# Kernel optimization log

Hardware: AMD Instinct MI355X
Metric: run time of the kernel (lower is better)

Reference implementation:

```python
import math
import jax
import jax.numpy as jnp
from jax import lax

D_MODEL = 1024
BATCH = 1
SEQ = 16384
DEPTH = 2
DEC_BATCH = 8
DEC_SEQ = 64
PAST_LEN = 4096

CHUNK = 64
Q_BLOCK = 128
EPS = 1e-6
NEG_INF = -1e30

A_HEADS = 8
A_HEAD_DIM = 64
A_VDIM = 2 * A_HEAD_DIM
A_QK = A_HEADS * A_VDIM
A_WIDTH = A_HEADS * A_VDIM

B_HEADS = 8
B_DK = 128
B_DV = 128
B_WIDTH = B_HEADS * B_DV
B_QKV = B_HEADS * (2 * B_DK + B_DV)
GDN_CONV = 4
GDN_CHUNK = CHUNK

D_FF = 2816
FFN_CONV = 3

COL_QA = A_QK
COL_KA = COL_QA + A_QK
COL_VA = COL_KA + A_WIDTH
COL_QKVB = COL_VA + B_QKV
COL_BETA = COL_QKVB + B_HEADS
COL_ALPHA = COL_BETA + B_HEADS
COL_Z = COL_ALPHA + B_WIDTH
COL_GA = COL_Z + D_MODEL
IN_COLS = COL_GA + D_MODEL
COL_SPLITS = (COL_QA, COL_KA, COL_VA, COL_QKVB, COL_BETA, COL_ALPHA, COL_Z, COL_GA)


def rmsnorm(x, g):
    xf = x.astype(jnp.float32)
    y = xf * lax.rsqrt(jnp.mean(xf * xf, axis=-1, keepdims=True) + EPS)
    return (y * g.astype(jnp.float32)).astype(x.dtype)


def l2norm(x):
    xf = x.astype(jnp.float32)
    return xf * lax.rsqrt(jnp.sum(xf * xf, axis=-1, keepdims=True) + EPS)


def lambda_init(layer):
    return 0.8 - 0.6 * math.exp(-0.3 * layer)


def causal_dwconv(x, buf, w, b=None):
    width = w.shape[0]
    t = x.shape[1]
    xp = jnp.concatenate([buf.astype(x.dtype), x], axis=1)
    y = xp[:, 0:t] * w[0]
    for j in range(1, width):
        y = y + xp[:, j:j + t] * w[j]
    if b is not None:
        y = y + b
    return y, xp[:, xp.shape[1] - (width - 1):]


def diff_attention(q, k, v, q_start, lam, lam_init, subln_g):
    bsz, t = q.shape[0], q.shape[1]
    n_keys = k.shape[1]
    qb = min(t, Q_BLOCK)
    nblk = t // qb
    k5 = k.reshape(bsz, n_keys, A_HEADS, 2, A_HEAD_DIM)
    k_pos = jnp.arange(n_keys)
    slopes = 2.0 ** (-8.0 * jnp.arange(1, A_HEADS + 1, dtype=jnp.float32) / A_HEADS)
    scale = A_HEAD_DIM ** -0.5
    qs = q.reshape(bsz, nblk, qb, A_HEADS, 2, A_HEAD_DIM).transpose(1, 0, 2, 3, 4, 5)
    starts = q_start + jnp.arange(nblk) * qb

    def block(args):
        qblk, start = args
        q_pos = start + jnp.arange(qb)
        s = jnp.einsum('bqhmd,bkhmd->bmhqk', qblk, k5).astype(jnp.float32) * scale
        dist = jnp.abs(q_pos[:, None] - k_pos[None, :]).astype(jnp.float32)
        visible = (k_pos[None, :] // CHUNK) <= (q_pos[:, None] // CHUNK)
        s = s - slopes[:, None, None] * dist
        s = jnp.where(visible, s, NEG_INF)
        p = jax.nn.softmax(s, axis=-1)
        p = p[:, 0] - lam * p[:, 1]
        return jnp.einsum('bhqk,bkhe->bqhe', p.astype(v.dtype), v)

    o = lax.map(block, (qs, starts))
    o = o.transpose(1, 0, 2, 3, 4).reshape(bsz, t, A_HEADS, A_VDIM)
    o = rmsnorm(o, subln_g) * (1.0 - lam_init)
    return o.reshape(bsz, t, A_WIDTH)


def gdn_chunk_step(S, inp):
    q, k, v, beta, g = inp
    c = q.shape[2]
    G = jnp.cumsum(g, axis=-1)
    incl = jnp.tril(jnp.ones((c, c), dtype=bool))
    strict = jnp.tril(jnp.ones((c, c), dtype=bool), -1)
    decay = jnp.where(incl, jnp.exp(jnp.where(incl, G[..., :, None] - G[..., None, :], 0.0)), 0.0)
    kb = k * beta[..., None]
    L = jnp.where(strict, jnp.einsum('bhid,bhjd->bhij', kb, k) * decay, 0.0)
    rhs = jnp.concatenate([v * beta[..., None], kb * jnp.exp(G)[..., None]], axis=-1)
    sol = lax.linalg.triangular_solve(L + jnp.eye(c, dtype=jnp.float32), rhs,
                                      left_side=True, lower=True, unit_diagonal=True)
    u, w = sol[..., :B_DV], sol[..., B_DV:]
    v_new = u - jnp.einsum('bhck,bhkv->bhcv', w, S)
    attn = jnp.einsum('bhid,bhjd->bhij', q, k) * decay
    o = (jnp.einsum('bhck,bhkv->bhcv', q * jnp.exp(G)[..., None], S)
         + jnp.einsum('bhij,bhjv->bhiv', attn, v_new))
    g_last = G[..., -1:]
    S_new = (S * jnp.exp(g_last)[..., None]
             + jnp.einsum('bhck,bhcv->bhkv', k * jnp.exp(g_last - G)[..., None], v_new))
    return S_new, o


def gdn_scan(S0, q, k, v, beta, g):
    bsz, t = q.shape[0], q.shape[1]
    c = min(t, GDN_CHUNK)
    n = t // c

    def chunks(a):
        a = a.reshape((bsz, n, c) + a.shape[2:])
        return jnp.swapaxes(jnp.swapaxes(a, 0, 1), 2, 3)

    S, o = lax.scan(gdn_chunk_step, S0, (chunks(q), chunks(k), chunks(v), chunks(beta), chunks(g)))
    o = o.transpose(1, 0, 3, 2, 4).reshape(bsz, t, B_HEADS, B_DV)
    return S, o


def trunk_layer(x, l, k_past, v_past, gdn_state, gdn_buf, ffn_buf, W):
    bsz, t, _ = x.shape
    xn = rmsnorm(x, W['norm_mix_g'][l])
    proj = xn @ W['w_in'][l]
    qa, ka, va, qkv_b, b_raw, a_raw, z, ga, gb = jnp.split(proj, COL_SPLITS, axis=-1)

    qa = qa.reshape(bsz, t, A_HEADS, A_VDIM)
    ka = ka.reshape(bsz, t, A_HEADS, A_VDIM)
    va = va.reshape(bsz, t, A_HEADS, A_VDIM)
    if k_past is None:
        k_all, v_all, past = ka, va, 0
    else:
        k_all = jnp.concatenate([k_past.astype(ka.dtype), ka], axis=1)
        v_all = jnp.concatenate([v_past.astype(va.dtype), va], axis=1)
        past = k_past.shape[1]
    lam0 = lambda_init(l)
    lq1 = W['lambda_q1'][l].astype(jnp.float32)
    lk1 = W['lambda_k1'][l].astype(jnp.float32)
    lq2 = W['lambda_q2'][l].astype(jnp.float32)
    lk2 = W['lambda_k2'][l].astype(jnp.float32)
    lam = jnp.exp(jnp.sum(lq1 * lk1)) - jnp.exp(jnp.sum(lq2 * lk2)) + lam0
    o_a = diff_attention(qa, k_all, v_all, past, lam, lam0, W['subln_g'][l])

    conv_out, new_gdn_buf = causal_dwconv(qkv_b, gdn_buf, W['gdn_conv_w'][l])
    conv_out = jax.nn.silu(conv_out)
    qb_, kb_, vb_ = jnp.split(conv_out, (B_HEADS * B_DK, 2 * B_HEADS * B_DK), axis=-1)
    qb_ = l2norm(qb_.reshape(bsz, t, B_HEADS, B_DK)) * (B_DK ** -0.5)
    kb_ = l2norm(kb_.reshape(bsz, t, B_HEADS, B_DK))
    vb_ = vb_.reshape(bsz, t, B_HEADS, B_DV).astype(jnp.float32)
    beta = jax.nn.sigmoid(b_raw.astype(jnp.float32))
    g = -jnp.exp(W['gdn_a_log'][l].astype(jnp.float32)) * jax.nn.softplus(
        a_raw.astype(jnp.float32) + W['gdn_dt_bias'][l].astype(jnp.float32))
    S_new, o_b = gdn_scan(gdn_state.astype(jnp.float32), qb_, kb_, vb_, beta, g)
    o_b = rmsnorm(o_b, W['gdn_norm_g'][l]) * jax.nn.silu(
        z.reshape(bsz, t, B_HEADS, B_DV).astype(jnp.float32))
    o_b = o_b.astype(x.dtype).reshape(bsz, t, B_WIDTH)

    merged = (jax.nn.sigmoid(ga) * (o_a @ W['w_proj_a'][l])
              + jax.nn.sigmoid(gb) * (o_b @ W['w_proj_b'][l]))
    h = x + merged @ W['w_out'][l]

    hn = rmsnorm(h, W['norm_ffn_g'][l])
    u = hn @ W['w_up'][l]
    u_c, new_ffn_buf = causal_dwconv(u, ffn_buf, W['ffn_conv_w'][l], W['ffn_conv_b'][l])
    gate, val = jnp.split(u_c, 2, axis=-1)
    y = h + (jax.nn.silu(gate) * val) @ W['w_down'][l]
    return y, ka, va, S_new.astype(x.dtype), new_gdn_buf, new_ffn_buf


def setup_inputs(seed: int = 0) -> dict:
    key = jax.random.key(seed)
    ks = jax.random.split(key, 32)
    f32 = jnp.float32

    def nrm(k, shape, scale):
        return jax.random.normal(k, shape, f32) * scale

    dt = jnp.exp(jax.random.uniform(ks[14], (DEPTH, B_HEADS), f32, math.log(1e-3), math.log(1e-1)))
    return {
        'x_prompt': nrm(ks[0], (BATCH, SEQ, D_MODEL), 1.0),
        'x_sample': nrm(ks[1], (DEC_BATCH, DEC_SEQ, D_MODEL), 1.0),
        'cache_k': nrm(ks[2], (DEPTH, DEC_BATCH, PAST_LEN, A_HEADS, A_VDIM), 1.0),
        'cache_v': nrm(ks[3], (DEPTH, DEC_BATCH, PAST_LEN, A_HEADS, A_VDIM), 1.0),
        'state_gdn': nrm(ks[4], (DEPTH, DEC_BATCH, B_HEADS, B_DK, B_DV), 0.1),
        'state_gdn_conv': nrm(ks[5], (DEPTH, DEC_BATCH, GDN_CONV - 1, B_QKV), 1.0),
        'state_ffn_conv': nrm(ks[6], (DEPTH, DEC_BATCH, FFN_CONV - 1, 2 * D_FF), 1.0),
        'norm_mix_g': 1.0 + nrm(ks[7], (DEPTH, D_MODEL), 0.02),
        'w_in': nrm(ks[8], (DEPTH, D_MODEL, IN_COLS), D_MODEL ** -0.5),
        'lambda_q1': nrm(ks[9], (DEPTH, A_HEAD_DIM), 0.1),
        'lambda_k1': nrm(ks[10], (DEPTH, A_HEAD_DIM), 0.1),
        'lambda_q2': nrm(ks[11], (DEPTH, A_HEAD_DIM), 0.1),
        'lambda_k2': nrm(ks[12], (DEPTH, A_HEAD_DIM), 0.1),
        'subln_g': 1.0 + nrm(ks[13], (DEPTH, A_VDIM), 0.02),
        'gdn_conv_w': nrm(ks[15], (DEPTH, GDN_CONV, B_QKV), GDN_CONV ** -0.5),
        'gdn_a_log': jnp.log(jax.random.uniform(ks[16], (DEPTH, B_HEADS), f32, 1.0, 16.0)),
        'gdn_dt_bias': dt + jnp.log(-jnp.expm1(-dt)),
        'gdn_norm_g': 1.0 + nrm(ks[17], (DEPTH, B_DV), 0.02),
        'w_proj_a': nrm(ks[18], (DEPTH, A_WIDTH, D_MODEL), A_WIDTH ** -0.5),
        'w_proj_b': nrm(ks[19], (DEPTH, B_WIDTH, D_MODEL), B_WIDTH ** -0.5),
        'w_out': nrm(ks[20], (DEPTH, D_MODEL, D_MODEL), D_MODEL ** -0.5),
        'norm_ffn_g': 1.0 + nrm(ks[21], (DEPTH, D_MODEL), 0.02),
        'w_up': nrm(ks[22], (DEPTH, D_MODEL, 2 * D_FF), D_MODEL ** -0.5),
        'ffn_conv_w': nrm(ks[23], (DEPTH, FFN_CONV, 2 * D_FF), FFN_CONV ** -0.5),
        'ffn_conv_b': nrm(ks[24], (DEPTH, 2 * D_FF), 0.01),
        'w_down': nrm(ks[25], (DEPTH, D_FF, D_MODEL), D_FF ** -0.5),
        'final_norm_g': 1.0 + nrm(ks[26], (D_MODEL,), 0.02),
    }


def reference(x_prompt, x_sample, cache_k, cache_v, state_gdn, state_gdn_conv, state_ffn_conv,
              norm_mix_g, w_in, lambda_q1, lambda_k1, lambda_q2, lambda_k2, subln_g,
              gdn_conv_w, gdn_a_log, gdn_dt_bias, gdn_norm_g, w_proj_a, w_proj_b, w_out,
              norm_ffn_g, w_up, ffn_conv_w, ffn_conv_b, w_down, final_norm_g):
    W = dict(norm_mix_g=norm_mix_g, w_in=w_in, lambda_q1=lambda_q1, lambda_k1=lambda_k1,
             lambda_q2=lambda_q2, lambda_k2=lambda_k2, subln_g=subln_g, gdn_conv_w=gdn_conv_w,
             gdn_a_log=gdn_a_log, gdn_dt_bias=gdn_dt_bias, gdn_norm_g=gdn_norm_g,
             w_proj_a=w_proj_a, w_proj_b=w_proj_b, w_out=w_out, norm_ffn_g=norm_ffn_g,
             w_up=w_up, ffn_conv_w=ffn_conv_w, ffn_conv_b=ffn_conv_b, w_down=w_down)

    xp = x_prompt
    bp = xp.shape[0]
    kp, vp, sp, gcp, fcp = [], [], [], [], []
    for l in range(DEPTH):
        s0 = jnp.zeros((bp, B_HEADS, B_DK, B_DV), jnp.float32)
        gbuf0 = jnp.zeros((bp, GDN_CONV - 1, B_QKV), xp.dtype)
        fbuf0 = jnp.zeros((bp, FFN_CONV - 1, 2 * D_FF), xp.dtype)
        xp, k_new, v_new, s_new, gc_new, fc_new = trunk_layer(xp, l, None, None, s0, gbuf0, fbuf0, W)
        kp.append(k_new); vp.append(v_new); sp.append(s_new); gcp.append(gc_new); fcp.append(fc_new)
    y_prompt = rmsnorm(xp, final_norm_g)

    xs = x_sample
# ... rest of the reference not shown
```

## Files before the change

### kernel.hip

```cpp
#include <hip/hip_runtime.h>
#include <hip/hip_cooperative_groups.h>
#include <cstdio>
#include <cstdint>
namespace cg = cooperative_groups;

#define LAS __attribute__((address_space(3)))
#define GAS __attribute__((address_space(1)))
typedef unsigned short bf16_t;
typedef short bf16x8 __attribute__((ext_vector_type(8)));
typedef short s16x4 __attribute__((ext_vector_type(4)));
typedef float f32x4 __attribute__((ext_vector_type(4)));
typedef float f32x16 __attribute__((ext_vector_type(16)));
typedef unsigned u32x4 __attribute__((ext_vector_type(4)));
typedef unsigned u32x2 __attribute__((ext_vector_type(2)));

#ifndef PROBE_SCAN
#define PROBE_SCAN 1
#endif
#ifndef PROBE_PREP
#define PROBE_PREP 1
#endif
#ifndef PROBE_MISC
#define PROBE_MISC 1
#endif
// ... 359 lines not shown
                for (int mp = 0; mp < 2; ++mp) {
                    f32x16 p0 = (f32x16){};
#pragma unroll
                    for (int ds = 0; ds < 4; ++ds) {
                        const bf16x8 qf = *(const bf16x8*)(lds + qaddr + (mp * 64 + ds * 16) * 2);
                        const bf16x8 a0 = *(const bf16x8*)(Kl + (lpk ^ ((mp * 8 + ds * 2) * 16)));
                        p0 = __builtin_amdgcn_mfma_f32_32x32x16_bf16(a0, qf, p0, 0, 0, 0);
                    }
                    const float mo = mp ? m2 : m1;
                    if (!diag) { const float cm = sl2 * dfl - mo;
#pragma unroll
                        for (int r = 0; r < 16; ++r) p0[r] = fmaf(sl2, (float)((r & 3) + 8 * (r >> 2)), p0[r]) + cm;
                    } else {
#pragma unroll
                        for (int r = 0; r < 16; ++r) p0[r] = p0[r] - sl2 * fabsf(dfl + (float)((r & 3) + 8 * (r >> 2))) - mo;
                    }
                    float mx = fmaxf(fmaxf(p0[0], p0[1]), p0[2]);
#pragma unroll
                    for (int r = 3; r < 15; r += 2) mx = fmaxf(fmaxf(mx, p0[r]), p0[r + 1]);
                    mx = fmaxf(mx, p0[15]);
                    { auto rr = __builtin_amdgcn_permlane32_swap(__float_as_uint(mx), __float_as_uint(mx), false, false); mx = fmaxf(__uint_as_float(rr[0]), __uint_as_float(rr[1])); }
                    const bool first = (u == 2 * tv + 1);
                    if (first || __any(mx > 8.f)) {
                        const float dl = first ? mx : fmaxf(mx, 0.f);
#pragma unroll
                        for (int r = 0; r < 16; ++r) p0[r] -= dl;
                        if (!first) { const float al = __builtin_amdgcn_exp2f(-dl);
                            if (mp == 0) { l1 *= al;
#pragma unroll
                                for (int nb = 0; nb < 4; ++nb) O1[nb] = O1[nb] * al; }
                            else { l2 *= al;
#pragma unroll
                                for (int nb = 0; nb < 4; ++nb) O2[nb] = O2[nb] * al; } }
                        if (mp == 0) m1 = mo + dl; else m2 = mo + dl;
                    }
                    float rsum = 0.f;
#pragma unroll
                    for (int r = 0; r < 16; ++r) { p0[r] = __builtin_amdgcn_exp2f(p0[r]); rsum += p0[r]; }
                    if (mp == 0) { l1 += rsum; PA[0] = pack8(p0[0], p0[1], p0[2], p0[3], p0[4], p0[5], p0[6], p0[7]); PA[1] = pack8(p0[8], p0[9], p0[10], p0[11], p0[12], p0[13], p0[14], p0[15]); }
                    else { l2 += rsum; PB[0] = pack8(p0[0], p0[1], p0[2], p0[3], p0[4], p0[5], p0[6], p0[7]); PB[1] = pack8(p0[8], p0[9], p0[10], p0[11], p0[12], p0[13], p0[14], p0[15]); }
                }
#pragma unroll
                for (int nb = 0; nb < 4; ++nb) {
#pragma unroll
                    for (int jj = 0; jj < 2; ++jj) { const unsigned char* vp = Vl + nb * 2048;
                        const s16x4 lo = *(const s16x4*)(vp + (lpv ^ ((2 * jj) * 16))), hh = *(const s16x4*)(vp + (lpv ^ ((2 * jj + 1) * 16)));
                        const bf16x8 vf = (bf16x8){lo[0], lo[1], lo[2], lo[3], hh[0], hh[1], hh[2], hh[3]};
                        O1[nb] = __builtin_amdgcn_mfma_f32_32x32x16_bf16(vf, PA[jj], O1[nb], 0, 0, 0);
                        O2[nb] = __builtin_amdgcn_mfma_f32_32x32x16_bf16(vf, PB[jj], O2[nb], 0, 0, 0); }
                    asm volatile("" : "+v"(O1[nb]), "+v"(O2[nb])); __builtin_amdgcn_sched_barrier(0); }
                asm volatile("" ::: "memory");
            }
        }
        if (kmax2p) {
            bool negl = true;
            if (active) { const float dist = (float)(qd + 4 * hi - 32 * u + 1);
                negl = (u <= 2 * tv + 1) && (dist > 0.f) && (bq1 - sl2 * dist - m1 < -48.f) && (bq2 - sl2 * dist - m2 < -48.f); }
            const bool wv = __all(negl);
            if (lane == 0) flg[(v & 1) * 8 + wave] = wv ? 1 : 0;
        }
    }
#undef AT_DMA
    if (active) {
        const int tid2 = fresh_tid(wave_s);
        const int q = tid2 & 31, hi = (tid2 >> 5) & 1;
        l1 += __shfl_xor(l1, 32); l2 += __shfl_xor(l2, 32);
        const float lam = lamp[0], oscale = lamp[1];
        const float i1 = 1.f / l1, i2 = lam / l2; float ssq = 0.f;
#pragma unroll
        for (int nb = 0; nb < 4; ++nb)
#pragma unroll
            for (int r = 0; r < 16; ++r) { const float od = O1[nb][r] * i1 - O2[nb][r] * i2; O1[nb][r] = od; ssq += od * od; }
        ssq += __shfl_xor(ssq, 32);
        const float rn = rsqrtf(ssq * (1.f / 128.f) + EPS) * oscale;
        bf16_t* orow = Og + (size_t)(32 * wave + q) * 1024;
#pragma unroll
        for (int nb = 0; nb < 4; ++nb)
#pragma unroll
            for (int rg = 0; rg < 4; ++rg) { const int dv0 = 32 * nb + 8 * rg + 4 * hi; const f32x4 g = *(const f32x4*)(subg + dv0);
                u32x2 w; w.x = pk2(O1[nb][4 * rg] * rn * g[0], O1[nb][4 * rg + 1] * rn * g[1]); w.y = pk2(O1[nb][4 * rg + 2] * rn * g[2], O1[nb][4 * rg + 3] * rn * g[3]);
                *(u32x2*)(orow + dv0) = w; }
    }
    __syncthreads();
}

__device__ __forceinline__ void cache_conv_unit(unsigned char* lds, const Params& p, unsigned char* ws, int l, int b, int kvb, int wave_s) {
    const int tid = fresh_tid(wave_s); const int lane = tid & 63, wave = wave_s;
    const float* ck = p.in[2] + ((size_t)(l * 8 + b) * PAST + 64 * kvb) * 1024; const float* cv = p.in[3] + ((size_t)(l * 8 + b) * PAST + 64 * kvb) * 1024;
    bf16_t* KS = (bf16_t*)(ws + WS_KS) + ((size_t)b * KVS + 64 * kvb) * 1024; bf16_t* VTS = (bf16_t*)(ws + WS_VTS);
    __syncthreads();
#pragma unroll 4
    for (int k = 0; k < 16; ++k) { const size_t e = ((size_t)k * 512 + tid) * 8; const f32x4 a = *(const f32x4*)(ck + e), c4 = *(const f32x4*)(ck + e + 4); st_bf8(KS + e, a, c4); }
    float* scr = (float*)(lds + wave * 8448);
#pragma unroll 1
    for (int j = 0; j < 4; ++j) { const int it = wave * 4 + j, dvb = it & 3, hh = it >> 2;
        transpose_item(cv + hh * 128 + 32 * dvb, 1024, VTS + ((size_t)((b * 8 + hh) * 128 + 32 * dvb)) * KVS + 64 * kvb, KVS, scr, lane); }
    asm volatile("s_waitcnt vmcnt(0)" ::: "memory");
    __syncthreads();
    if (tid == 0) { __builtin_amdgcn_fence(__ATOMIC_RELEASE, "agent");
        __hip_atomic_fetch_add((unsigned*)(ws + WS_CTL) + 48 + l * 8 + b, 1u, __ATOMIC_RELAXED, __HIP_MEMORY_SCOPE_AGENT); }
}

constexpr int GP_LM = 0, GP_AT = 64 * 64 * 4, GP_SM = GP_AT + 64 * 65 * 4, GP_QC = GP_SM + 1024, GP_KC = GP_QC + 64 * 129 * 4, GP_VC = GP_KC + 64 * 129 * 4;
__device__ __forceinline__ void gdn_prep_unit(unsigned char* lds, const Params& p, int l, int ch, int h, int wave_s) {
    const int tid = fresh_tid(wave_s);
    const int lane = tid & 63, wave = wave_s;
    float* qc = (float*)(lds + GP_QC); float* kc = (float*)(lds + GP_KC); float* vc = (float*)(lds + GP_VC); float* Lm = (float*)(lds + GP_LM); float* AT = (float*)(lds + GP_AT);
    float* sG = (float*)(lds + GP_SM); float* sB = sG + 64; float* sRq = sG + 128; float* sRk = sG + 192;
    const bf16_t* QKVB = (const bf16_t*)(p.ws + WS_QKVB); const float* BA = (const float*)(p.ws + WS_BA);
    unsigned char* blob = p.ws + WS_GDNP + (size_t)(h * 264 + ch) * BLOB;
    const int m0 = ch * 64; const bool samp = ch >= 256; const int sb = ch - 256;
    __syncthreads();
    if (tid < 384) {
        const int part = tid >> 7, c = tid & 127;
        const int col = (part == 0 ? 2048 : (part == 1 ? 1024 : 0)) + h * 128 + c;
        float* dstc = (part == 0 ? vc : (part == 1 ? kc : qc)) + c;
        const float* cw = INP(14) + (size_t)l * 4 * 3072 + col;
        const float w0 = cw[0], w1 = cw[3072], w2 = cw[2 * 3072], w3 = cw[3 * 3072];
        float x3, x2, x1;
        if (samp) { const float* sc = INP(5) + ((size_t)(l * 8 + sb) * 3) * 3072 + col; x3 = sc[0]; x2 = sc[3072]; x1 = sc[2 * 3072]; }
        else if (ch == 0) { x3 = 0.f; x2 = 0.f; x1 = 0.f; }
        else { const bf16_t* pr = QKVB + (size_t)(m0 - 3) * 3072 + col; x3 = bf2f(pr[0]); x2 = bf2f(pr[3072]); x1 = bf2f(pr[2 * 3072]); }
        const bf16_t* xp = QKVB + (size_t)m0 * 3072 + col;
        bf16_t raw[64];
#pragma unroll
        for (int i = 0; i < 64; ++i) raw[i] = xp[(size_t)i * 3072];
#pragma unroll
        for (int i = 0; i < 64; ++i) {
            const float x0 = bf2f(raw[i]);
            float y = w0 * x3 + w1 * x2 + w2 * x1 + w3 * x0; y = siluf_(y);
            x3 = x2; x2 = x1; x1 = x0;
            dstc[i * 129] = y;
        }
    } else if (tid < 448) {
        const int i = tid - 384;
        const float braw = BA[(size_t)(m0 + i) * 16 + h], araw = BA[(size_t)(m0 + i) * 16 + 8 + h];
        const float xx = araw + INP(16)[l * 8 + h];
        const float sp = xx > 20.f ? xx : log1pf(__expf(xx));
        float G = -__expf(INP(15)[l * 8 + h]) * sp;
#pragma unroll
        for (int o = 1; o < 64; o <<= 1) { const float tt = __shfl_up(G, o); if (i >= o) G += tt; }
        sG[i] = G; sB[i] = sigmoidf_(braw);
    }
    __syncthreads();
    {
#pragma unroll
        for (int rr = 0; rr < 8; ++rr) { const int row = wave * 8 + rr;
            const float a = qc[row * 129 + lane], b = qc[row * 129 + 64 + lane], c2 = kc[row * 129 + lane], d2 = kc[row * 129 + 64 + lane];
            const float sq = wave_sum(a * a + b * b), sk = wave_sum(c2 * c2 + d2 * d2);
            if (lane == 0) { sRq[row] = rsqrtf(sq + EPS) * 0.08838834764831845f; sRk[row] = rsqrtf(sk + EPS); } }
    }
    __syncthreads();
    {
        const int fi = lane & 15, fk = lane >> 4;
#pragma unroll 1
        for (int tt = 0; tt < 4; ++tt) {
            const int tile = wave * 4 + tt, isq = tile >> 4, ti = (tile >> 2) & 3, tj = tile & 3;
            if (ti < tj) continue;
            const float* X = isq ? qc : kc;
            f32x4 d = (f32x4){0.f, 0.f, 0.f, 0.f};
#pragma unroll 8
            for (int s = 0; s < 32; ++s) {
                const float a = X[(16 * ti + fi) * 129 + 4 * s + fk], b = kc[(16 * tj + fi) * 129 + 4 * s + fk];
                d = __builtin_amdgcn_mfma_f32_16x16x4f32(a, b, d, 0, 0, 0);
            }
            const int j = 16 * tj + fi; const float gj = sG[j], rkj = sRk[j];
#pragma unroll
            for (int r = 0; r < 4; ++r) { const int i = 16 * ti + 4 * fk + r; const float gi = sG[i];
                const float dec = __expf(fminf(gi - gj, 0.f));
                if (isq) AT[i * 65 + j] = (i >= j) ? sRq[i] * rkj * d[r] * dec : 0.f;
                else Lm[i * 64 + j] = (i > j) ? sB[i] * sRk[i] * rkj * d[r] * dec : 0.f; }
        }
        for (int e = tid; e < 64 * 64; e += 512) { const int i = e >> 6, j = e & 63; if ((i >> 4) < (j >> 4)) { Lm[i * 64 + j] = 0.f; AT[i * 65 + j] = 0.f; } }
    }
    __syncthreads();
    const float glast = sG[63];
    if (tid < 256) {
        float xr[64];
        if (tid < 128) {
#pragma unroll
            for (int i = 0; i < 64; ++i) xr[i] = vc[i * 129 + tid] * sB[i];
        } else {
#pragma unroll
// ... 43 lines not shown
    }
    asm volatile("s_waitcnt vmcnt(0)" ::: "memory");
    __syncthreads();
    if (tid == 0) { __builtin_amdgcn_fence(__ATOMIC_RELEASE, "agent");
        __hip_atomic_store((unsigned*)(p.ws + WS_CTL) + 8192 + l * 2112 + h * 264 + ch, 1u, __ATOMIC_RELAXED, __HIP_MEMORY_SCOPE_AGENT); }
}

constexpr int SC_OT = 2 * BLOB_A;
__device__ __forceinline__ void gdn_scan_unit(unsigned char* lds, unsigned char* ws, const float* gn, int ch0, int nsteps, int h, const float* S0, float* Sout, int wave_s, unsigned* rdy) {
    const int tid = fresh_tid(wave_s);
    const int lane = tid & 63, wave = wave_s, n = lane & 31, hi = lane >> 5;
    const unsigned char* blob0 = ws + WS_GDNP + (size_t)(h * 264 + ch0) * BLOB;
    const size_t bstep = (size_t)BLOB;
    float* ot = (float*)(lds + SC_OT);
    const bf16_t* Z = (const bf16_t*)(ws + WS_Z); bf16_t* OB = (bf16_t*)(ws + WS_OB);
#define SC_WAITRDY(a_, b_) do { if (tid == 0) { for (int k_ = (a_); k_ < (b_); ++k_) { unsigned sp_ = 0; \
            while (__hip_atomic_load(rdy + k_, __ATOMIC_RELAXED, __HIP_MEMORY_SCOPE_AGENT) == 0u) { __builtin_amdgcn_s_sleep(8); if (++sp_ > (1u << 24)) break; } } } \
        asm volatile("s_waitcnt vmcnt(0) lgkmcnt(0)" ::: "memory"); __builtin_amdgcn_s_barrier(); asm volatile("" ::: "memory"); \
        __builtin_amdgcn_fence(__ATOMIC_ACQUIRE, "agent"); } while (0)
    __syncthreads();
    SC_WAITRDY(0, nsteps < 32 ? nsteps : 32);
    LAS unsigned char* lds3 = (LAS unsigned char*)lds;
#define SC_DMA(src_, stage_) do { _Pragma("unroll") for (int k_ = 0; k_ < 14; ++k_) \
        __builtin_amdgcn_global_load_lds((const unsigned*)((src_) + (size_t)(((wave - 4) * 14 + k_) * 1024) + (unsigned)(lane * 16)), \
            (LAS unsigned*)(lds3 + (stage_) * BLOB_A + ((wave - 4) * 14 + k_) * 1024), 16, 0, 0); } while (0)
#define SC_BS(s) pack8(S[(s) >> 1][8 * ((s) & 1)], S[(s) >> 1][8 * ((s) & 1) + 1], S[(s) >> 1][8 * ((s) & 1) + 2], S[(s) >> 1][8 * ((s) & 1) + 3], S[(s) >> 1][8 * ((s) & 1) + 4], S[(s) >> 1][8 * ((s) & 1) + 5], S[(s) >> 1][8 * ((s) & 1) + 6], S[(s) >> 1][8 * ((s) & 1) + 7])
#define SC_NORM(cc, zz) do { const size_t mb_ = ((size_t)(ch0 + (cc)) * 64) * 1024 + h * 128; \
        float ssq_ = 0.f; \
        _Pragma("unroll") for (int k = 0; k < 8; ++k) { const f32x4 t4 = *(const f32x4*)(ot + nrow * 132 + 32 * nqd + 4 * k); ssq_ += (t4[0] * t4[0] + t4[1] * t4[1]) + (t4[2] * t4[2] + t4[3] * t4[3]); } \
        ssq_ += __shfl_xor(ssq_, 1); ssq_ += __shfl_xor(ssq_, 2); \
        const float rstd = rsqrtf(ssq_ * (1.f / 128.f) + EPS); bf16_t* op = OB + mb_ + nmoff; \
        _Pragma("unroll") for (int k = 0; k < 4; ++k) { const float* gg = gq + 8 * k; \
            const f32x4 oa = *(const f32x4*)(ot + nrow * 132 + 32 * nqd + 8 * k), ob = *(const f32x4*)(ot + nrow * 132 + 32 * nqd + 8 * k + 4); \
            u32x4 w; w.x = pk2(oa[0] * rstd * gg[0] * siluf_(bflo(zz[k].x)), oa[1] * rstd * gg[1] * siluf_(bfhi(zz[k].x))); \
            w.y = pk2(oa[2] * rstd * gg[2] * siluf_(bflo(zz[k].y)), oa[3] * rstd * gg[3] * siluf_(bfhi(zz[k].y))); \
            w.z = pk2(ob[0] * rstd * gg[4] * siluf_(bflo(zz[k].z)), ob[1] * rstd * gg[5] * siluf_(bfhi(zz[k].z))); \
            w.w = pk2(ob[2] * rstd * gg[6] * siluf_(bflo(zz[k].w)), ob[3] * rstd * gg[7] * siluf_(bfhi(zz[k].w))); \
            *(GAS u32x4*)(op + 8 * k) = w; } } while (0)
    if (wave < 4) {
        f32x16 S[4], Ua[2]; float ega = 0.f;
#pragma unroll
        for (int kt = 0; kt < 4; ++kt)
#pragma unroll
            for (int r = 0; r < 16; ++r) S[kt][r] = S0 ? S0[(size_t)(32 * kt + crow(r, hi)) * 128 + 32 * wave + n] : 0.f;
#define SC_ULD(UR, EG, cc) do { const unsigned char* ub_ = blob0 + (size_t)(cc) * bstep; \
            _Pragma("unroll") for (int i = 0; i < 2; ++i) UR[i] = *(const GAS f32x16*)(ub_ + (size_t)(BLOB_U + (wave * 2 + i) * 4096) + (unsigned)(lane * 64)); \
            EG = *(const GAS float*)(ub_ + BLOB_EG); } while (0)
#define SC_LDP12(F, s_) do { F[0] = *(const bf16x8*)(Al + ((s_)) * 1024); F[1] = *(const bf16x8*)(Al + (8 + (s_)) * 1024); F[2] = *(const bf16x8*)(Al + 16384 + ((s_)) * 1024); F[3] = *(const bf16x8*)(Al + 16384 + (8 + (s_)) * 1024); } while (0)
#define SC_LDROW(F, base_, f0_) do { _Pragma("unroll") for (int j_ = 0; j_ < 4; ++j_) F[j_] = *(const bf16x8*)(Al + (base_) + ((f0_) + j_) * 1024); } while (0)
#define SC_G12(s_, CUR, NXT, LOADNEXT) do { LOADNEXT; __builtin_amdgcn_sched_barrier(0); { const bf16x8 bs = SC_BS(s_); \
            vn[0] = __builtin_amdgcn_mfma_f32_32x32x16_bf16(CUR[0], bs, vn[0], 0, 0, 0); vn[1] = __builtin_amdgcn_mfma_f32_32x32x16_bf16(CUR[1], bs, vn[1], 0, 0, 0); \
            o[0] = __builtin_amdgcn_mfma_f32_32x32x16_bf16(CUR[2], bs, o[0], 0, 0, 0); o[1] = __builtin_amdgcn_mfma_f32_32x32x16_bf16(CUR[3], bs, o[1], 0, 0, 0); } \
            asm volatile("" : "+v"(vn[0]), "+v"(vn[1]), "+v"(o[0]), "+v"(o[1])); __builtin_amdgcn_sched_barrier(0); } while (0)
#define SC_GROW(ACC, CUR, NXT, LOADNEXT) do { LOADNEXT; __builtin_amdgcn_sched_barrier(0); \
            _Pragma("unroll") for (int j_ = 0; j_ < 4; ++j_) ACC = __builtin_amdgcn_mfma_f32_32x32x16_bf16(CUR[j_], bV[j_], ACC, 0, 0, 0); \
            asm volatile("" : "+v"(ACC)); __builtin_amdgcn_sched_barrier(0); } while (0)
#define SC_CSTEP(c, UR, EG) do { \
            const unsigned char* A = lds + ((c) & 1) * BLOB_A; \
            const float eg = EG; \
            f32x16 vn[2]; vn[0] = UR[0]; vn[1] = UR[1]; \
            if ((c) + 1 < nsteps) SC_ULD(UR, EG, (c) + 1); \
              \
            const unsigned char* Al = A + lane * 16; \
            bf16x8 F0[4], F1[4]; f32x16 o[2]; o[0] = (f32x16){}; o[1] = (f32x16){}; \
            SC_LDP12(F0, 0); \
            SC_G12(0, F0, F1, SC_LDP12(F1, 1)); SC_G12(1, F1, F0, SC_LDP12(F0, 2)); SC_G12(2, F0, F1, SC_LDP12(F1, 3)); SC_G12(3, F1, F0, SC_LDP12(F0, 4)); \
            SC_G12(4, F0, F1, SC_LDP12(F1, 5)); SC_G12(5, F1, F0, SC_LDP12(F0, 6)); SC_G12(6, F0, F1, SC_LDP12(F1, 7)); SC_G12(7, F1, F0, SC_LDROW(F0, 32768, 0)); \
            bf16x8 bV[4]; \
            _Pragma("unroll") for (int s = 0; s < 4; ++s) { const int i = s >> 1, b = 8 * (s & 1); \
                bV[s] = pack8(vn[i][b], vn[i][b + 1], vn[i][b + 2], vn[i][b + 3], vn[i][b + 4], vn[i][b + 5], vn[i][b + 6], vn[i][b + 7]); } \
            SC_GROW(o[0], F0, F1, SC_LDROW(F1, 32768, 4)); \
            SC_GROW(o[1], F1, F0, SC_LDROW(F0, 40960, 0)); \
            S[0] = S[0] * eg; SC_GROW(S[0], F0, F1, SC_LDROW(F1, 40960, 4)); \
            S[1] = S[1] * eg; SC_GROW(S[1], F1, F0, SC_LDROW(F0, 40960, 8)); \
            S[2] = S[2] * eg; SC_GROW(S[2], F0, F1, SC_LDROW(F1, 40960, 12)); \
            S[3] = S[3] * eg; SC_GROW(S[3], F1, F0, (void)0); \
            asm volatile("s_waitcnt lgkmcnt(0)\n\ts_barrier" ::: "memory");     \
            _Pragma("unroll") for (int i = 0; i < 2; ++i) \
                _Pragma("unroll") for (int r = 0; r < 16; ++r) ot[(32 * i + crow(r, hi)) * 132 + 32 * wave + n] = o[i][r]; \
            asm volatile("s_waitcnt lgkmcnt(0)\n\ts_barrier" ::: "memory");     \
        } while (0)
        SC_ULD(Ua, ega, 0);
        __syncthreads();
        for (int c = 0; c < nsteps; ++c) { if ((c & 31) == 16 && c + 16 < nsteps) SC_WAITRDY(c + 16, c + 48 < nsteps ? c + 48 : nsteps); SC_CSTEP(c, Ua, ega); }
#undef SC_ULD
#undef SC_CSTEP
        { const int t3 = fresh_tid(wave_s), n3 = t3 & 31, hi3 = (t3 >> 5) & 1;
#pragma unroll
        for (int kt = 0; kt < 4; ++kt)
#pragma unroll
            for (int r = 0; r < 16; ++r) Sout[(size_t)(32 * kt + crow(r, hi3)) * 128 + 32 * wave + n3] = S[kt][r]; }
    } else {
        const int lt = tid - 256, nrow = lt >> 2, nqd = lt & 3; const unsigned nmoff = (unsigned)(nrow * 1024 + 32 * nqd);
        u32x4 zn[4];
        float* gq = (float*)(lds + SC_OT + 64 * 132 * 4) + 32 * nqd;
        if (lt < 128) ((float*)(lds + SC_OT + 64 * 132 * 4))[lt] = gn[lt];
        u32x4 pa[14], pb[14];
        const unsigned lo16 = (unsigned)lt * 16u;
#define SC_LD(dst, cc) do { const unsigned char* sb_ = blob0 + (size_t)(cc) * bstep; _Pragma("unroll") for (int k_ = 0; k_ < 14; ++k_) dst[k_] = *(const GAS u32x4*)(sb_ + (size_t)(4096 * k_) + lo16); } while (0)
#define SC_ST(src, stage_) do { unsigned char* sd_ = lds + (stage_) * BLOB_A; _Pragma("unroll") for (int k_ = 0; k_ < 14; ++k_) *(u32x4*)(sd_ + lo16 + 4096 * k_) = src[k_]; } while (0)
#define SC_STEP(c, PREG) do { \
            u32x4 zc[4]; \
            _Pragma("unroll") for (int k = 0; k < 4; ++k) zc[k] = zn[k]; \
            { const bf16_t* zp = Z + ((size_t)(ch0 + (c)) * 64) * 1024 + h * 128 + nmoff; \
              _Pragma("unroll") for (int k = 0; k < 4; ++k) zn[k] = *(const GAS u32x4*)(zp + 8 * k); } \
            if ((c) + 1 < nsteps) SC_ST(PREG, ((c) + 1) & 1);          \
            if ((c) + 3 < nsteps) SC_LD(PREG, (c) + 3);                 \
            if ((c) > 0) SC_NORM((c) - 1, zc); \
            asm volatile("s_waitcnt lgkmcnt(0)\n\ts_barrier" ::: "memory");     \
            asm volatile("s_waitcnt lgkmcnt(0)\n\ts_barrier" ::: "memory");     \
        } while (0)
        SC_DMA(blob0, 0);
        if (1 < nsteps) SC_LD(pa, 1);
        if (2 < nsteps) SC_LD(pb, 2);
        __syncthreads();
        for (int c = 0; c < nsteps; c += 8) {
            if ((c & 31) == 16 && c + 16 < nsteps) SC_WAITRDY(c + 16, c + 48 < nsteps ? c + 48 : nsteps);
            SC_STEP(c, pa);
            if (c + 1 < nsteps) SC_STEP(c + 1, pb);
            if (c + 2 < nsteps) SC_STEP(c + 2, pa);
            if (c + 3 < nsteps) SC_STEP(c + 3, pb);
            if (c + 4 < nsteps) SC_STEP(c + 4, pa);
            if (c + 5 < nsteps) SC_STEP(c + 5, pb);
            if (c + 6 < nsteps) SC_STEP(c + 6, pa);
            if (c + 7 < nsteps) SC_STEP(c + 7, pb);
        }
#undef SC_LD
#undef SC_ST
#undef SC_STEP
        SC_NORM(nsteps - 1, zn);
    }
    __syncthreads();
#undef SC_WAITRDY
#undef SC_DMA
#undef SC_BS
#undef SC_NORM
}


#define XB_TMO      128
#define XB_XCNT(j)  (256  + 64 * (j))
#define XB_XSUB(j)  (1280 + 64 * (j))
#define XB_XGEN(j)  (2304 + 64 * (j))
#define XB_TOP      3328
#define XB_TOPGEN   3392
#define XCD_BAR_WORDS 3456
#define XB_SPIN_CAP (1u << 18)
__device__ __forceinline__ unsigned xb_ld(unsigned* p)              { return __hip_atomic_load(p, __ATOMIC_RELAXED, __HIP_MEMORY_SCOPE_AGENT); }
__device__ __forceinline__ unsigned xb_add(unsigned* p, unsigned v) { return __hip_atomic_fetch_add(p, v, __ATOMIC_RELAXED, __HIP_MEMORY_SCOPE_AGENT); }
__device__ __forceinline__ unsigned xb_xcc_id() { return (unsigned)__builtin_amdgcn_s_getreg((3 << 11) | 20) & 0xFu; }
#define XB_SPIN(cond, bar) do { unsigned _sp = 0; while (cond) { __builtin_amdgcn_s_sleep(1); \
    if ((++_sp & 255u) == 0u) { if (xb_ld(&(bar)[XB_TMO])) break; if (_sp > XB_SPIN_CAP) { atomicAdd(&(bar)[XB_TMO], 1u); break; } } } } while (0)
struct XcdBarrier { unsigned* bar; unsigned x; volatile LAS unsigned* st; };
__device__ __forceinline__ XcdBarrier xcd_barrier_post(unsigned* bar, volatile LAS unsigned* st, bool leader) {
    XcdBarrier b; b.bar = bar; b.x = xb_xcc_id(); b.st = st;
    if (leader) (void)xb_add(&bar[XB_XCNT(b.x)], 1u);
    return b;
}
__device__ __forceinline__ void xcd_barrier_complete(unsigned* bar, unsigned x, unsigned& nloc, unsigned& nx) {
    const unsigned G = gridDim.x * gridDim.y * gridDim.z;
    unsigned sum, cnt, mine, sp = 0u;
    for (;;) {
        sum = 0u; cnt = 0u; mine = 0u;
#pragma unroll
        for (unsigned j = 0; j < 16; ++j) { const unsigned c = xb_ld(&bar[XB_XCNT(j)]); sum += c; cnt += (c > 0u) ? 1u : 0u; mine = (j == x) ? c : mine; }
        if (sum == G) break;
        __builtin_amdgcn_s_sleep(1);
        if ((++sp & 255u) == 0u) { if (xb_ld(&bar[XB_TMO])) break; if (sp > XB_SPIN_CAP) { atomicAdd(&bar[XB_TMO], 1u); break; } }
    }
    nloc = mine > 0u ? mine : 1u; nx = cnt > 0u ? cnt : 1u;
}
__device__ __forceinline__ void xcd_barrier(const XcdBarrier& b, bool leader) {
    asm volatile("s_waitcnt vmcnt(0)" ::: "memory");
    __syncthreads();
    if (leader) {
        unsigned* bar = b.bar;
        __builtin_amdgcn_s_waitcnt(0);
        unsigned nloc = b.st[0], nx = b.st[1];
        if (nloc == 0u) { xcd_barrier_complete(bar, b.x, nloc, nx); b.st[0] = nloc; b.st[1] = nx; }
        const unsigned old = xb_add(&bar[XB_XSUB(b.x)], 1u);
        const unsigned gen = old / nloc;
        if (old + 1u == (gen + 1u) * nloc) {
            __builtin_amdgcn_fence(__ATOMIC_RELEASE, "agent");
            asm volatile("s_waitcnt vmcnt(0)" ::: "memory");
            const unsigned og = xb_add(&bar[XB_TOP], 1u);
            const unsigned tg = og / nx;
            if (og + 1u == (tg + 1u) * nx) xb_add(&bar[XB_TOPGEN], 1u);
            else XB_SPIN(xb_ld(&bar[XB_TOPGEN]) == tg, bar);
            __builtin_amdgcn_fence(__ATOMIC_ACQUIRE, "agent");
            xb_add(&bar[XB_XGEN(b.x)], 1u);
            asm volatile("s_waitcnt vmcnt(0)" ::: "memory");
        } else {
            XB_SPIN(xb_ld(&bar[XB_XGEN(b.x)]) == gen, bar);
            __builtin_amdgcn_fence(__ATOMIC_ACQUIRE, "agent");
            asm volatile("s_waitcnt vmcnt(0)" ::: "memory");
        }
    }
    __syncthreads();
}
#define IDS const int tid = fresh_tid(wave_s); const int lane = tid & 63, wave = wave_s; const int gw = bid * 8 + wave; const size_t gtid = (size_t)bid * 512 + tid; (void)lane; (void)gw; (void)gtid;
#define GSYNC() xcd_barrier(xbar, fresh_tid(wave_s) == 0)
template <int l>
__device__ __forceinline__ void layer_body(const Params& p, unsigned char* lds, int* s_item_p, int wave_s, const XcdBarrier& xbar) {
    const int G = gridDim.x, bid = blockIdx.x;
    const int NGW = G * 8; const size_t NGT = (size_t)G * 512;
#define PHASE_WS unsigned char* ws = p.ws; asm volatile("" : "+s"(ws)); float* outp = p.out; asm volatile("" : "+s"(outp)); unsigned* ctl = (unsigned*)(ws + WS_CTL); float* ssq = (float*)(ws + WS_SSP); float* X = (float*)(ws + WS_X); bf16_t* XN = (bf16_t*)(ws + WS_XN); unsigned char* wl = ws + WS_W + (size_t)l * W_LSTRIDE; (void)ctl; (void)ssq; (void)X; (void)XN; (void)wl; (void)outp;
    LAS unsigned char* lds3 = (LAS unsigned char*)lds;
    (void)NGW; (void)NGT;
#define s_item (*s_item_p)
        {
            PHASE_WS
            pg8::Gemm g{XN, (const bf16_t*)wl, M, NIN, 1024}; pg8::StaticOrder S; S.init(M, NIN, G, bid);
            EpiIn E; E.ss = ssq + (size_t)(2 * l) * M * 16; E.QA = (bf16_t*)(ws + WS_QA); E.KP = (bf16_t*)(ws + WS_KP); E.KS = (bf16_t*)(ws + WS_KS); E.VTP = (bf16_t*)(ws + WS_VTP); E.VTS = (bf16_t*)(ws + WS_VTS);
            E.QKVB = (bf16_t*)(ws + WS_QKVB); E.Z = (bf16_t*)(ws + WS_Z); E.GA = (bf16_t*)(ws + WS_GA); E.GB = (bf16_t*)(ws + WS_GB); E.BA = (float*)(ws + WS_BA);
            E.okp = outp + O_KP + (size_t)l * 16777216; E.ovp = outp + O_VP + (size_t)l * 16777216; E.oks = outp + O_KS + (size_t)l * 524288; E.ovs = outp + O_VS + (size_t)l * 524288;
            E.ogcp = outp + O_GCP + (size_t)l * 9216; E.ogcs = outp + O_GCS + (size_t)l * 73728;

#ifndef NO_G1
            pg8::gemm_phase<EpiIn, true, true>(lds3, g, S, E, wave_s);
#endif
        }
        GSYNC();
        {
            PHASE_WS
            IDS
#ifndef NO_PREP
            {
                const bf16_t* KPp = (const bf16_t*)(ws + WS_KP); float mxr = 0.f;
                for (int row = gw; row < TP; row += NGW) { const u32x4 a = *(const u32x4*)(KPp + (size_t)row * 1024 + lane * 16), b = *(const u32x4*)(KPp + (size_t)row * 1024 + lane * 16 + 8);
                    float ss = (bflo(a.x) * bflo(a.x) + bfhi(a.x) * bfhi(a.x)) + (bflo(a.y) * bflo(a.y) + bfhi(a.y) * bfhi(a.y)) + (bflo(a.z) * bflo(a.z) + bfhi(a.z) * bfhi(a.z)) + (bflo(a.w) * bflo(a.w) + bfhi(a.w) * bfhi(a.w))
                             + (bflo(b.x) * bflo(b.x) + bfhi(b.x) * bfhi(b.x)) + (bflo(b.y) * bflo(b.y) + bfhi(b.y) * bfhi(b.y)) + (bflo(b.z) * bflo(b.z) + bfhi(b.z) * bfhi(b.z)) + (bflo(b.w) * bflo(b.w) + bfhi(b.w) * bfhi(b.w));
                    ss += __shfl_xor(ss, 1); ss += __shfl_xor(ss, 2); mxr = fmaxf(mxr, ss); }
                if ((lane & 3) == 0) atomicMax(ctl + 16 + l * 16 + (lane >> 2), __float_as_uint(mxr));
            }
#endif
        }
        GSYNC();
        {
            PHASE_WS
            float lam, lam0;
            { float s1 = 0.f, s2 = 0.f;
              const float* q1 = INP(9) + l * 64; const float* k1 = INP(10) + l * 64; const float* q2 = INP(11) + l * 64; const float* k2 = INP(12) + l * 64;
              for (int i = 0; i < 64; ++i) { s1 += q1[i] * k1[i]; s2 += q2[i] * k2[i]; }
              lam0 = uni(0.8f - 0.6f * __expf(-0.3f * (float)l)); lam = uni(__expf(s1) - __expf(s2) + lam0); }
            if (fresh_tid(wave_s) == 0) { ((float*)s_item_p)[1] = lam; ((float*)s_item_p)[2] = 1.f - lam0; }
            const float* subg = INP(13) + l * 128;
            for (;;) {
                __syncthreads();
                if (fresh_tid(wave_s) == 0) s_item = (int)atomicAdd(ctl + l, 1u);
                __syncthreads();
                asm volatile("" : "+s"(ws), "+s"(outp));
                int it = __builtin_amdgcn_readfirstlane(s_item);
                if (it >= 3272) break;
                int kind, idx;
                if (it < 8) { kind = 0; idx = it; }
                else if (it < 72) { kind = 3; idx = it - 8; }
                else if (it < 328) { kind = 1; idx = it - 72; }
                else if (it < 840) { kind = 5; idx = it - 328; }
                else if (it < 904) { kind = 2; idx = it - 840; }
                else if (it < 2976) { const int r = it - 904, blk = r / 296, o = r - blk * 296; if (o < 64) { kind = 3; idx = 64 + blk * 64 + o; } else { kind = 1; idx = 256 + blk * 232 + (o - 64); } }
                else if (it < 3208) { kind = 1; idx = 1880 + (it - 2976); }
                else { kind = 4; idx = it - 3208; }
                unsigned* rdyb = ctl + 8192 + l * 2112;
                if (kind == 0) {
                    gdn_scan_unit(lds, ws, INP(17) + l * 128, 0, 256, idx, nullptr, outp + O_GP + (size_t)l * 131072 + (size_t)idx * 16384, wave_s, rdyb + idx * 264);
                } else if (kind == 1) {
                    gdn_prep_unit(lds, p, l, idx >> 3, idx & 7, wave_s);
                } else if (kind == 5) {
                    cache_conv_unit(lds, p, ws, l, idx & 7, idx >> 3, wave_s);
                } else if (kind == 2) {
                    const int b = idx >> 3, h = idx & 7; const float sl2 = uni(exp2f(-(float)(h + 1)) * LOG2E);
                    {
                        if (fresh_tid(wave_s) == 0) { unsigned sp = 0; while (__hip_atomic_load(ctl + 48 + l * 8 + b, __ATOMIC_RELAXED, __HIP_MEMORY_SCOPE_AGENT) < 64u) { __builtin_amdgcn_s_sleep(8); if (++sp > (1u << 24)) break; } }
                        __syncthreads(); __builtin_amdgcn_fence(__ATOMIC_ACQUIRE, "agent"); }
                    attn_unit(lds, (const bf16_t*)(ws + WS_QA) + (size_t)(TP + 64 * b) * 1024 + h * 128, (const bf16_t*)(ws + WS_KS) + (size_t)b * KVS * 1024 + h * 128,
                              (const bf16_t*)(ws + WS_VTS) + (size_t)((b * 8 + h) * 128) * KVS, KVS, (bf16_t*)(ws + WS_OA) + (size_t)(TP + 64 * b) * 1024 + h * 128,
                              2, PAST, 65, sl2, (const float*)s_item_p + 1, subg, wave_s, nullptr);
                } else if (kind == 3) {
                    const int qb = 63 - (idx >> 3), h = idx & 7; const float sl2 = uni(exp2f(-(float)(h + 1)) * LOG2E);
                    attn_unit(lds, (const bf16_t*)(ws + WS_QA) + (size_t)(256 * qb) * 1024 + h * 128, (const bf16_t*)(ws + WS_KP) + h * 128,
                              (const bf16_t*)(ws + WS_VTP) + (size_t)(h * 128) * TP, TP, (bf16_t*)(ws + WS_OA) + (size_t)(256 * qb) * 1024 + h * 128,
                              8, 256 * qb, 4 * qb + 4, sl2, (const float*)s_item_p + 1, subg, wave_s, ctl + 16 + l * 16 + h * 2);
                } else {
                    const int b = idx >> 3, h = idx & 7;
                    gdn_scan_unit(lds, ws, INP(17) + l * 128, 256 + b, 1, h, INP(4) + ((size_t)(l * 8 + b) * 8 + h) * 16384, outp + O_GS + (size_t)l * 1048576 + ((size_t)b * 8 + h) * 16384, wave_s, rdyb + h * 264 + 256 + b);
                }
            }
        }
        GSYNC();
        {
            PHASE_WS
            pg8::StaticOrder S; S.init(M, 1024, G, bid);
            { pg8::Gemm g{(const bf16_t*)(ws + WS_OA), (const bf16_t*)(wl + 19 * MiB), M, 1024, 1024}; EpiGateA E{(const bf16_t*)(ws + WS_GA), (float*)(ws + WS_MG)};

#if !defined(NO_G2) && !defined(NO_G2A)
              pg8::gemm_phase<EpiGateA, true, true>(lds3, g, S, E, wave_s);
#endif
 }
            __syncthreads();
            { pg8::Gemm g{(const bf16_t*)(ws + WS_OB), (const bf16_t*)(wl + 21 * MiB), M, 1024, 1024}; EpiGateB E{(const bf16_t*)(ws + WS_GB), (const float*)(ws + WS_MG), (bf16_t*)(ws + WS_MERGED)};

#if !defined(NO_G2) && !defined(NO_G2B)
              pg8::gemm_phase<EpiGateB, true, true>(lds3, g, S, E, wave_s);
#endif
 }
        }
        GSYNC();
        {
            PHASE_WS
            pg8::Gemm g{(const bf16_t*)(ws + WS_MERGED), (const bf16_t*)(wl + 23 * MiB), M, 1024, 1024}; pg8::StaticOrder S; S.init(M, 1024, G, bid);
            EpiRes E{X, INP(21) + l * 1024, XN, ssq + (size_t)(2 * l + 1) * M * 16};
#if !defined(NO_G2) && !defined(NO_G2R)
            pg8::gemm_phase<EpiRes, true, true>(lds3, g, S, E, wave_s);
#endif
        }
        GSYNC();
        {
            PHASE_WS
            pg8::Gemm g{XN, (const bf16_t*)(wl + 25 * MiB), M, FF2, 1024}; pg8::StaticOrder S; S.init(M, FF2, G, bid);
            EpiUp E{ssq + (size_t)(2 * l + 1) * M * 16, (bf16_t*)(ws + WS_U), outp + O_FCP + (size_t)l * 11264, outp + O_FCS + (size_t)l * 90112};
#if !defined(NO_G2) && !defined(NO_G2U)
            pg8::gemm_phase<EpiUp, true, true>(lds3, g, S, E, wave_s);
#endif
        }
        GSYNC();
        {
            PHASE_WS
            IDS
            const bf16_t* U = (const bf16_t*)(ws + WS_U); bf16_t* ACT = (bf16_t*)(ws + WS_ACT);
            const float* cw = INP(23) + (size_t)l * 3 * FF2; const float* cb = INP(24) + (size_t)l * FF2;
            for (size_t it_ = gtid; it_ < (size_t)(M / 16) * 352 * PROBE_MISC; it_ += NGT) { const size_t it = it_ % ((size_t)(M / 16) * 352);
                const int seg = (int)(it / 352), cg8 = (int)(it % 352), f0 = cg8 * 8, r0 = seg * 16;
                float wg[3][8], wv[3][8], bg[8], bv[8];
#pragma unroll
                for (int j = 0; j < 8; ++j) { bg[j] = cb[f0 + j]; bv[j] = cb[FF + f0 + j];
#pragma unroll
                    for (int k = 0; k < 3; ++k) { wg[k][j] = cw[k * FF2 + f0 + j]; wv[k][j] = cw[k * FF2 + FF + f0 + j]; } }
                float g2[8], g1[8], v2[8], v1[8];
                const bool samp = r0 >= TP; const int spos = samp ? ((r0 - TP) & 63) : r0;
                if (spos == 0) {
                    if (samp) { const float* sc = INP(6) + ((size_t)(l * 8 + ((r0 - TP) >> 6)) * 2) * FF2;
#pragma unroll
                        for (int j = 0; j < 8; ++j) { g2[j] = sc[f0 + j]; v2[j] = sc[FF + f0 + j]; g1[j] = sc[FF2 + f0 + j]; v1[j] = sc[FF2 + FF + f0 + j]; } }
                    else {
#pragma unroll
                        for (int j = 0; j < 8; ++j) { g2[j] = 0.f; v2[j] = 0.f; g1[j] = 0.f; v1[j] = 0.f; } }
                } else {
                    const u32x4 a2 = *(const u32x4*)(U + (size_t)(r0 - 2) * FF2 + f0), b2 = *(const u32x4*)(U + (size_t)(r0 - 2) * FF2 + FF + f0);
                    const u32x4 a1 = *(const u32x4*)(U + (size_t)(r0 - 1) * FF2 + f0), b1 = *(const u32x4*)(U + (size_t)(r0 - 1) * FF2 + FF + f0);
                    g2[0] = bflo(a2.x); g2[1] = bfhi(a2.x); g2[2] = bflo(a2.y); g2[3] = bfhi(a2.y); g2[4] = bflo(a2.z); g2[5] = bfhi(a2.z); g2[6] = bflo(a2.w); g2[7] = bfhi(a2.w);
                    v2[0] = bflo(b2.x); v2[1] = bfhi(b2.x); v2[2] = bflo(b2.y); v2[3] = bfhi(b2.y); v2[4] = bflo(b2.z); v2[5] = bfhi(b2.z); v2[6] = bflo(b2.w); v2[7] = bfhi(b2.w);
                    g1[0] = bflo(a1.x); g1[1] = bfhi(a1.x); g1[2] = bflo(a1.y); g1[3] = bfhi(a1.y); g1[4] = bflo(a1.z); g1[5] = bfhi(a1.z); g1[6] = bflo(a1.w); g1[7] = bfhi(a1.w);
                    v1[0] = bflo(b1.x); v1[1] = bfhi(b1.x); v1[2] = bflo(b1.y); v1[3] = bfhi(b1.y); v1[4] = bflo(b1.z); v1[5] = bfhi(b1.z); v1[6] = bflo(b1.w); v1[7] = bfhi(b1.w);
                }
#pragma unroll 4
                for (int rr = 0; rr < 16; ++rr) {
                    const size_t row = (size_t)(r0 + rr);
// ... 110 lines not shown
```

Before: 4.863 ms.

## Move KV cache conversion into an earlier phase and unroll the scan loop

The KV-cache bf16 conversion and V transpose no longer run as dynamically scheduled work items with atomic ready counters. They now run as a grid-strided loop at the start of the prep phase, before the work queue begins. This drops the 512 queue items and the spin-wait that made sample attention wait for its cache blocks. It adds a fixed conversion cost ahead of the queue, where before that work overlapped with the attention and scan items. The GDN scan step loop is also manually unrolled by 4.

```diff
diff --git a/kernel.hip b/kernel.hip
--- a/kernel.hip
+++ b/kernel.hip
@@ -465,23 +465,6 @@
                 *(u32x2*)(orow + dv0) = w; }
     }
     __syncthreads();
-}
-
-__device__ __forceinline__ void cache_conv_unit(unsigned char* lds, const Params& p, unsigned char* ws, int l, int b, int kvb, int wave_s) {
-    const int tid = fresh_tid(wave_s); const int lane = tid & 63, wave = wave_s;
-    const float* ck = p.in[2] + ((size_t)(l * 8 + b) * PAST + 64 * kvb) * 1024; const float* cv = p.in[3] + ((size_t)(l * 8 + b) * PAST + 64 * kvb) * 1024;
-    bf16_t* KS = (bf16_t*)(ws + WS_KS) + ((size_t)b * KVS + 64 * kvb) * 1024; bf16_t* VTS = (bf16_t*)(ws + WS_VTS);
-    __syncthreads();
-#pragma unroll 4
-    for (int k = 0; k < 16; ++k) { const size_t e = ((size_t)k * 512 + tid) * 8; const f32x4 a = *(const f32x4*)(ck + e), c4 = *(const f32x4*)(ck + e + 4); st_bf8(KS + e, a, c4); }
-    float* scr = (float*)(lds + wave * 8448);
-#pragma unroll 1
-    for (int j = 0; j < 4; ++j) { const int it = wave * 4 + j, dvb = it & 3, hh = it >> 2;
-        transpose_item(cv + hh * 128 + 32 * dvb, 1024, VTS + ((size_t)((b * 8 + hh) * 128 + 32 * dvb)) * KVS + 64 * kvb, KVS, scr, lane); }
-    asm volatile("s_waitcnt vmcnt(0)" ::: "memory");
-    __syncthreads();
-    if (tid == 0) { __builtin_amdgcn_fence(__ATOMIC_RELEASE, "agent");
-        __hip_atomic_fetch_add((unsigned*)(ws + WS_CTL) + 48 + l * 8 + b, 1u, __ATOMIC_RELAXED, __HIP_MEMORY_SCOPE_AGENT); }
 }
 
 constexpr int GP_LM = 0, GP_AT = 64 * 64 * 4, GP_SM = GP_AT + 64 * 65 * 4, GP_QC = GP_SM + 1024, GP_KC = GP_QC + 64 * 129 * 4, GP_VC = GP_KC + 64 * 129 * 4;
@@ -691,7 +674,13 @@
         } while (0)
         SC_ULD(Ua, ega, 0);
         __syncthreads();
-        for (int c = 0; c < nsteps; ++c) { if ((c & 31) == 16 && c + 16 < nsteps) SC_WAITRDY(c + 16, c + 48 < nsteps ? c + 48 : nsteps); SC_CSTEP(c, Ua, ega); }
+        for (int c = 0; c < nsteps; c += 4) {
+            if ((c & 31) == 16 && c + 16 < nsteps) SC_WAITRDY(c + 16, c + 48 < nsteps ? c + 48 : nsteps);
+            SC_CSTEP(c, Ua, ega);
+            if (c + 1 < nsteps) SC_CSTEP(c + 1, Ua, ega);
+            if (c + 2 < nsteps) SC_CSTEP(c + 2, Ua, ega);
+            if (c + 3 < nsteps) SC_CSTEP(c + 3, Ua, ega);
+        }
 #undef SC_ULD
 #undef SC_CSTEP
         { const int t3 = fresh_tid(wave_s), n3 = t3 & 31, hi3 = (t3 >> 5) & 1;
@@ -833,6 +822,15 @@
         {
             PHASE_WS
             IDS
+            const float* ck = INP(2) + (size_t)l * 8 * PAST * 1024; const float* cv = INP(3) + (size_t)l * 8 * PAST * 1024;
+            bf16_t* KS = (bf16_t*)(ws + WS_KS); bf16_t* VTS = (bf16_t*)(ws + WS_VTS);
+            for (size_t i_ = gtid; i_ < (size_t)8 * PAST * 128 * PROBE_MISC; i_ += NGT) { const size_t i = i_ % ((size_t)8 * PAST * 128); const size_t b = i / ((size_t)PAST * 128), rem = i % ((size_t)PAST * 128);
+                const f32x4 a = *(const f32x4*)(ck + i * 8), c4 = *(const f32x4*)(ck + i * 8 + 4); st_bf8(KS + b * (size_t)KVS * 1024 + rem * 8, a, c4); }
+            float* scr = (float*)(lds + wave * 8448);
+            __syncthreads();
+            for (int it_ = gw; it_ < 8 * 8 * 4 * 64 * PROBE_MISC; it_ += NGW) { const int it = it_ & 16383; const int kvb = it & 63, dvb = (it >> 6) & 3, hh = (it >> 8) & 7, b = it >> 11;
+                transpose_item(cv + ((size_t)(b * PAST + 64 * kvb)) * 1024 + hh * 128 + 32 * dvb, 1024, VTS + ((size_t)((b * 8 + hh) * 128 + 32 * dvb)) * KVS + 64 * kvb, KVS, scr, lane); }
+            __syncthreads();
 #ifndef NO_PREP
             {
                 const bf16_t* KPp = (const bf16_t*)(ws + WS_KP); float mxr = 0.f;
@@ -860,28 +858,22 @@
                 __syncthreads();
                 asm volatile("" : "+s"(ws), "+s"(outp));
                 int it = __builtin_amdgcn_readfirstlane(s_item);
-                if (it >= 3272) break;
+                if (it >= 2760) break;
                 int kind, idx;
                 if (it < 8) { kind = 0; idx = it; }
                 else if (it < 72) { kind = 3; idx = it - 8; }
                 else if (it < 328) { kind = 1; idx = it - 72; }
-                else if (it < 840) { kind = 5; idx = it - 328; }
-                else if (it < 904) { kind = 2; idx = it - 840; }
-                else if (it < 2976) { const int r = it - 904, blk = r / 296, o = r - blk * 296; if (o < 64) { kind = 3; idx = 64 + blk * 64 + o; } else { kind = 1; idx = 256 + blk * 232 + (o - 64); } }
-                else if (it < 3208) { kind = 1; idx = 1880 + (it - 2976); }
-                else { kind = 4; idx = it - 3208; }
+                else if (it < 392) { kind = 2; idx = it - 328; }
+                else if (it < 2464) { const int r = it - 392, blk = r / 296, o = r - blk * 296; if (o < 64) { kind = 3; idx = 64 + blk * 64 + o; } else { kind = 1; idx = 256 + blk * 232 + (o - 64); } }
+                else if (it < 2696) { kind = 1; idx = 1880 + (it - 2464); }
+                else { kind = 4; idx = it - 2696; }
                 unsigned* rdyb = ctl + 8192 + l * 2112;
                 if (kind == 0) {
                     gdn_scan_unit(lds, ws, INP(17) + l * 128, 0, 256, idx, nullptr, outp + O_GP + (size_t)l * 131072 + (size_t)idx * 16384, wave_s, rdyb + idx * 264);
                 } else if (kind == 1) {
                     gdn_prep_unit(lds, p, l, idx >> 3, idx & 7, wave_s);
-                } else if (kind == 5) {
-                    cache_conv_unit(lds, p, ws, l, idx & 7, idx >> 3, wave_s);
                 } else if (kind == 2) {
                     const int b = idx >> 3, h = idx & 7; const float sl2 = uni(exp2f(-(float)(h + 1)) * LOG2E);
-                    {
-                        if (fresh_tid(wave_s) == 0) { unsigned sp = 0; while (__hip_atomic_load(ctl + 48 + l * 8 + b, __ATOMIC_RELAXED, __HIP_MEMORY_SCOPE_AGENT) < 64u) { __builtin_amdgcn_s_sleep(8); if (++sp > (1u << 24)) break; } }
-                        __syncthreads(); __builtin_amdgcn_fence(__ATOMIC_ACQUIRE, "agent"); }
                     attn_unit(lds, (const bf16_t*)(ws + WS_QA) + (size_t)(TP + 64 * b) * 1024 + h * 128, (const bf16_t*)(ws + WS_KS) + (size_t)b * KVS * 1024 + h * 128,
                               (const bf16_t*)(ws + WS_VTS) + (size_t)((b * 8 + h) * 128) * KVS, KVS, (bf16_t*)(ws + WS_OA) + (size_t)(TP + 64 * b) * 1024 + h * 128,
                               2, PAST, 65, sl2, (const float*)s_item_p + 1, subg, wave_s, nullptr);
```

Result: faster. 4.762 ms (-2.1%).
